# Performance work log

Measured on AMD Instinct MI355X. Metric: run time of the kernel, lower is better.

Reference implementation:

```python
"""Hybrid streaming-encoder residual block (Griffin-style parallel gated branches).

Inputs:
  x          (BATCH, SEQ, D_MODEL) float32 residual stream
  positions  (BATCH, SEQ) int32 frame positions (rotary angles and chunk ids)
  parameters stacked over a leading DEPTH axis
Output:
  (BATCH, SEQ, D_MODEL) float32

Per layer:
  h = RMSNorm_pre(x)
  [q|k|v|z_att|b|c|u|z_conv|g_att|g_conv] = h @ W_in   (single combined projection)
  branch A: differential attention (chunk-causal, partial rotary), per-head RMSNorm,
            * SiLU(z_att), projected to D_MODEL
  branch B: short gated conv  b * conv3_causal(c * u), * SiLU(z_conv), projected to D_MODEL
  m = sigmoid(g_att) * yA + sigmoid(g_conv) * yB
  x = x + RMSNorm_post(m @ W_out)
"""
import math
import jax, jax.numpy as jnp
from jax import lax
import numpy as np

D_MODEL = 1024
BATCH = 4
SEQ = 8192
DEPTH = 1

CHUNK = 64
Q_BLOCK = 128
ATT_HEADS = 4
ATT_HEAD_DIM = 64
ATT_V_DIM = 2 * ATT_HEAD_DIM
ATT_QK_WIDTH = 2 * ATT_HEADS * ATT_HEAD_DIM
ATT_WIDTH = ATT_HEADS * ATT_V_DIM
CONV_WIDTH = D_MODEL // 2
CONV_K = 3
ROPE_THETA = 500000.0
ROPE_DIM = ATT_HEAD_DIM // 4
NORM_EPS = 1e-6
SUBLN_EPS = 1e-5
N_BRANCH = 2
SPLIT_SIZES = (ATT_QK_WIDTH, ATT_QK_WIDTH, ATT_WIDTH, ATT_WIDTH,
               CONV_WIDTH, CONV_WIDTH, CONV_WIDTH, CONV_WIDTH,
               D_MODEL, D_MODEL)
IN_WIDTH = sum(SPLIT_SIZES)


def rmsnorm(x, w, eps):
    xf = x.astype(jnp.float32)
    xf = xf * lax.rsqrt(jnp.mean(xf * xf, axis=-1, keepdims=True) + eps)
    return (xf * w.astype(jnp.float32)).astype(x.dtype)


def partial_rotary(t, positions):
    half = ROPE_DIM // 2
    freqs = ROPE_THETA ** (-jnp.arange(0, ROPE_DIM, 2, dtype=jnp.float32) / ROPE_DIM)
    ang = positions.astype(jnp.float32)[..., None] * freqs
    cos = jnp.cos(ang)[:, :, None, :].astype(t.dtype)
    sin = jnp.sin(ang)[:, :, None, :].astype(t.dtype)
    t1, t2, rest = t[..., :half], t[..., half:ROPE_DIM], t[..., ROPE_DIM:]
    return jnp.concatenate([t1 * cos - t2 * sin, t2 * cos + t1 * sin, rest], axis=-1)


def diff_attention(q, k, v, positions, lam):
    b, s = q.shape[0], q.shape[1]
    nb = s // Q_BLOCK
    scale = 1.0 / math.sqrt(ATT_HEAD_DIM)
    k_chunk = positions // CHUNK
    q_blocks = jnp.moveaxis(q.reshape(b, nb, Q_BLOCK, 2 * ATT_HEADS, ATT_HEAD_DIM), 1, 0)
    p_blocks = jnp.moveaxis(positions.reshape(b, nb, Q_BLOCK), 1, 0)

    def one_block(args):
        qb, pb = args
        sc = jnp.einsum('bqhd,bkhd->bhqk', qb, k,
                        preferred_element_type=jnp.float32) * scale
        mask = k_chunk[:, None, None, :] <= (pb // CHUNK)[:, None, :, None]
        sc = jnp.where(mask, sc, jnp.finfo(jnp.float32).min)
        pr = jax.nn.softmax(sc, axis=-1).reshape(b, ATT_HEADS, 2, Q_BLOCK, s)
        a = pr[:, :, 0] - lam * pr[:, :, 1]
        return jnp.einsum('bhqk,bkhe->bqhe', a.astype(v.dtype), v)

    out = lax.map(one_block, (q_blocks, p_blocks))
    return jnp.moveaxis(out, 0, 1).reshape(b, s, ATT_HEADS, ATT_V_DIM)


def short_conv(u, w):
    return lax.conv_general_dilated(u, w.astype(u.dtype), window_strides=(1,),
                                    padding=[(CONV_K - 1, 0)],
                                    dimension_numbers=('NWC', 'WIO', 'NWC'),
                                    feature_group_count=CONV_WIDTH)


def setup_inputs(seed: int = 0) -> dict:
    key = jax.random.key(seed)
    ks = jax.random.split(key, 16)
    f32 = jnp.float32
    x = jax.random.normal(ks[0], (BATCH, SEQ, D_MODEL), f32)
    positions = jnp.broadcast_to(jnp.arange(SEQ, dtype=jnp.int32)[None, :], (BATCH, SEQ))
    pre_norm_w = 1.0 + 0.02 * jax.random.normal(ks[1], (DEPTH, D_MODEL), f32)
    w_in = jax.random.normal(ks[2], (DEPTH, D_MODEL, IN_WIDTH), f32) * D_MODEL ** -0.5
    merge_bias = 0.01 * jax.random.normal(ks[3], (DEPTH, N_BRANCH, D_MODEL), f32)
    lambda_q1 = 0.1 * jax.random.normal(ks[4], (DEPTH, ATT_HEAD_DIM), f32)
    lambda_k1 = 0.1 * jax.random.normal(ks[5], (DEPTH, ATT_HEAD_DIM), f32)
    lambda_q2 = 0.1 * jax.random.normal(ks[6], (DEPTH, ATT_HEAD_DIM), f32)
    lambda_k2 = 0.1 * jax.random.normal(ks[7], (DEPTH, ATT_HEAD_DIM), f32)
    subln_w = 1.0 + 0.02 * jax.random.normal(ks[8], (DEPTH, ATT_V_DIM), f32)
    w_att_out = jax.random.normal(ks[9], (DEPTH, ATT_WIDTH, D_MODEL), f32) * ATT_WIDTH ** -0.5
    conv_w = jax.random.normal(ks[10], (DEPTH, CONV_K, 1, CONV_WIDTH), f32) * CONV_K ** -0.5
    w_conv_out = jax.random.normal(ks[11], (DEPTH, CONV_WIDTH, D_MODEL), f32) * CONV_WIDTH ** -0.5
    w_out = jax.random.normal(ks[12], (DEPTH, D_MODEL, D_MODEL), f32) * D_MODEL ** -0.5
    post_norm_w = 1.0 + 0.02 * jax.random.normal(ks[13], (DEPTH, D_MODEL), f32)
    return {"x": x, "positions": positions, "pre_norm_w": pre_norm_w, "w_in": w_in,
            "merge_bias": merge_bias, "lambda_q1": lambda_q1, "lambda_k1": lambda_k1,
            "lambda_q2": lambda_q2, "lambda_k2": lambda_k2, "subln_w": subln_w,
            "w_att_out": w_att_out, "conv_w": conv_w, "w_conv_out": w_conv_out,
            "w_out": w_out, "post_norm_w": post_norm_w}


def reference(x, positions, pre_norm_w, w_in, merge_bias, lambda_q1, lambda_k1,
              lambda_q2, lambda_k2, subln_w, w_att_out, conv_w, w_conv_out,
              w_out, post_norm_w):
    b, s, _ = x.shape
    split_idx = list(np.cumsum(SPLIT_SIZES)[:-1])
    for layer in range(DEPTH):
        lambda_init = 0.8 - 0.6 * math.exp(-0.3 * layer)
        h = rmsnorm(x, pre_norm_w[layer], NORM_EPS)
        proj = h @ w_in[layer]
        (q, k, v, z_att, gb, gc, u, z_conv, g_att, g_conv) = jnp.split(proj, split_idx, axis=-1)

        q = partial_rotary(q.reshape(b, s, 2 * ATT_HEADS, ATT_HEAD_DIM), positions)
        k = partial_rotary(k.reshape(b, s, 2 * ATT_HEADS, ATT_HEAD_DIM), positions)
        v = v.reshape(b, s, ATT_HEADS, ATT_V_DIM)
        lam = (jnp.exp(jnp.sum(lambda_q1[layer].astype(jnp.float32) * lambda_k1[layer].astype(jnp.float32)))
               - jnp.exp(jnp.sum(lambda_q2[layer].astype(jnp.float32) * lambda_k2[layer].astype(jnp.float32)))
               + lambda_init)
        att = diff_attention(q, k, v, positions, lam)
        att = rmsnorm(att, subln_w[layer], SUBLN_EPS) * (1.0 - lambda_init)
        att = att.reshape(b, s, ATT_WIDTH) * jax.nn.silu(z_att)
        y_att = att @ w_att_out[layer]

        cv = gb * short_conv(gc * u, conv_w[layer])
        y_conv = (cv * jax.nn.silu(z_conv)) @ w_conv_out[layer]

        m = (jax.nn.sigmoid(g_att + merge_bias[layer, 0]) * y_att
             + jax.nn.sigmoid(g_conv + merge_bias[layer, 1]) * y_conv)
        x = x + rmsnorm(m @ w_out[layer], post_norm_w[layer], NORM_EPS)
    return x
```

## Files before the change

kernel.hip:

```cpp
#include <hip/hip_runtime.h>
#include <cstdio>
#include <cstdint>
namespace pg8 {
#define PG8_LAS __attribute__((address_space(3)))
typedef unsigned short bf16_t;
typedef short bf16x8 __attribute__((ext_vector_type(8)));
typedef float f32x4 __attribute__((ext_vector_type(4)));
typedef unsigned u32x4 __attribute__((ext_vector_type(4)));
constexpr int BM = 256, BK = 64, HALF = 128, HTB = HALF * BK * 2  , STAGE_BYTES = 8 * HTB, NXCD = 8, WGM = 8;

__host__ __device__ __forceinline__ int lds_byte(int r, int c) { const int st = (r >> 4) * 2 + (c >> 5), rr = r & 15, cc = c & 31, ob = rr * 64 + cc * 2; return st * 1024 + (ob ^ (((ob >> 9) & 1) << 5)); }
__host__ __device__ __forceinline__ void stage_rc(int b, int& R, int& C) { const int st = b / 1024, sb = b % 1024, swz = sb ^ (((sb >> 9) & 1) << 5); R = (st >> 1) * 16 + swz / 64; C = (st & 1) * 32 + (swz % 64) / 2; }
__host__ __device__ __forceinline__ int perm32(int rho) { const int n = rho >> 4, i = rho & 15; return 8 * (i >> 2) + 4 * n + (i & 3); }

struct Unit { int pm, pn; };
struct Gemm { const bf16_t* A; const bf16_t* Bt; int M, N, K; };

struct StaticOrder {
    int nM, nN, nwg, G, c;
    __host__ __device__ void init(int M, int N, int G_, int c_) { nM = M / BM; nN = N / BM; nwg = nM * nN; G = G_; c = c_; }
    __host__ __device__ bool next(int i, Unit& u) const {
        const long L = (long)i * G + c; if (L >= nwg) return false;
        int wgid = (int)L; { const int q = nwg / NXCD, r = nwg % NXCD, xcd = wgid % NXCD, off = wgid / NXCD; wgid = (xcd < r ? xcd * (q + 1) : r * (q + 1) + (xcd - r) * q) + off; }
        const int nig = WGM * nN, gid = wgid / nig, fm = gid * WGM, gsz = (nM - fm) < WGM ? (nM - fm) : WGM;
        u.pm = fm + ((wgid % nig) % gsz); u.pn = (wgid % nig) / gsz; return true;
    }
    __device__ __forceinline__ void a_ready(const Unit&) const {}
    __device__ __forceinline__ void done(const Unit&) const {}
};

__device__ __forceinline__ unsigned cvt_pk_bf16(float lo, float hi) { unsigned r; asm volatile("v_cvt_pk_bf16_f32 %0, %1, %2" : "=v"(r) : "v"(lo), "v"(hi)); return r; }
typedef float f32x2 __attribute__((ext_vector_type(2)));
__device__ __forceinline__ float bflo(unsigned w) { return __uint_as_float(w << 16); }
__device__ __forceinline__ float bfhi(unsigned w) { return __uint_as_float(w & 0xffff0000u); }
struct EpiProj {
    static constexpr bool PERM = true, AFTER_DRAIN = false;
    bf16_t* O; int ldc; const float* rot; float qscale;
    __device__ __forceinline__ bool keep(const Unit&) const { return false; }
    __device__ __forceinline__ void operator()(f32x4 (&acc)[2][2][4][2], const Unit& u, int wr, int wc, int fr, int fq) const {
        const int row0 = u.pm * BM + wr * 64 + fr, col0 = u.pn * BM + wc * 32 + 8 * fq;
        const bool rotw = (u.pn < 4) && !(wc & 1);
        const float sc = (u.pn < 2) ? qscale : 1.f;
        const float sgn = (fq == 0) ? -1.f : 1.f; const bool rl = fq < 2;
#pragma unroll
        for (int ai = 0; ai < 2; ++ai)
#pragma unroll
            for (int m = 0; m < 4; ++m) { const int row = row0 + ai * HALF + m * 16; bf16_t* rowp = O + (size_t)row * ldc + col0;
                f32x4 c0 = {1.f, 1.f, 1.f, 1.f}, c1 = c0, s0 = {0.f, 0.f, 0.f, 0.f}, s1 = s0;
                if (rotw) { const f32x4* rp = (const f32x4*)(rot + (size_t)row * 16); c0 = rp[0]; c1 = rp[1]; s0 = rp[2] * sgn; s1 = rp[3] * sgn; }
#pragma unroll
                for (int bj = 0; bj < 2; ++bj) { f32x4 v0 = acc[ai][bj][m][0], v1 = acc[ai][bj][m][1];
                    if (rotw) { f32x4 p0, p1;
#pragma unroll
                        for (int e = 0; e < 4; ++e) { p0[e] = __shfl_xor(v0[e], 16); p1[e] = __shfl_xor(v1[e], 16); }
                        if (rl) { v0 = v0 * c0 + p0 * s0; v1 = v1 * c1 + p1 * s1; } }
                    v0 = v0 * sc; v1 = v1 * sc; u32x4 w; w.x = cvt_pk_bf16(v0[0], v0[1]); w.y = cvt_pk_bf16(v0[2], v0[3]); w.z = cvt_pk_bf16(v1[0], v1[1]); w.w = cvt_pk_bf16(v1[2], v1[3]);
                    *(u32x4*)(rowp + bj * HALF) = w; } }
    }
};
struct EpiMerge {
    static constexpr bool PERM = true, AFTER_DRAIN = false;
    const bf16_t* proj; int ldp; const float* mbias; bf16_t* MB; int nMt;
    __device__ __forceinline__ bool keep(const Unit& u) const { return u.pm < nMt; }
    __device__ __forceinline__ void operator()(f32x4 (&acc)[2][2][4][2], const Unit& u, int wr, int wc, int fr, int fq) const {
        const bool second = u.pm >= nMt; const int pm = second ? u.pm - nMt : u.pm, pn = second ? u.pn - 4 : u.pn;
        const int row0 = pm * BM + wr * 64 + fr, col0 = pn * BM + wc * 32 + 8 * fq;
        f32x4 ba[2][2], bc[2][2];
#pragma unroll
        for (int bj = 0; bj < 2; ++bj)
#pragma unroll
            for (int n = 0; n < 2; ++n) { ba[bj][n] = *(const f32x4*)(mbias + col0 + bj * HALF + 4 * n); bc[bj][n] = *(const f32x4*)(mbias + 1024 + col0 + bj * HALF + 4 * n); }
#pragma unroll
        for (int ai = 0; ai < 2; ++ai)
#pragma unroll
            for (int m = 0; m < 4; ++m) { const int row = row0 + ai * HALF + m * 16; const bf16_t* pr = proj + (size_t)row * ldp + col0;
#pragma unroll
                for (int bj = 0; bj < 2; ++bj) {
                    const u32x4 ga = *(const u32x4*)(pr + 4096 + bj * HALF), gc = *(const u32x4*)(pr + 5120 + bj * HALF);
                    f32x4 xa0 = {bflo(ga.x), bfhi(ga.x), bflo(ga.y), bfhi(ga.y)}, xa1 = {bflo(ga.z), bfhi(ga.z), bflo(ga.w), bfhi(ga.w)};
                    f32x4 xc0 = {bflo(gc.x), bfhi(gc.x), bflo(gc.y), bfhi(gc.y)}, xc1 = {bflo(gc.z), bfhi(gc.z), bflo(gc.w), bfhi(gc.w)};
                    xa0 = xa0 + ba[bj][0]; xa1 = xa1 + ba[bj][1]; xc0 = xc0 + bc[bj][0]; xc1 = xc1 + bc[bj][1];
                    f32x4 f0, f1;
#pragma unroll
                    for (int e = 0; e < 4; ++e) {
                        const float ec0 = 1.f + __expf(fminf(-xc0[e], 80.f)), ec1 = 1.f + __expf(fminf(-xc1[e], 80.f));
                        if (!second) { const float ea0 = 1.f + __expf(fminf(-xa0[e], 80.f)), ea1 = 1.f + __expf(fminf(-xa1[e], 80.f));
                            f0[e] = ec0 * __builtin_amdgcn_rcpf(ea0); f1[e] = ec1 * __builtin_amdgcn_rcpf(ea1); }
                        else { f0[e] = __builtin_amdgcn_rcpf(ec0); f1[e] = __builtin_amdgcn_rcpf(ec1); } }
                    const f32x4 v0 = acc[ai][bj][m][0] * f0, v1 = acc[ai][bj][m][1] * f1;
                    if (!second) { acc[ai][bj][m][0] = v0; acc[ai][bj][m][1] = v1; }
                    else { u32x4 w; w.x = cvt_pk_bf16(v0[0], v0[1]); w.y = cvt_pk_bf16(v0[2], v0[3]); w.z = cvt_pk_bf16(v1[0], v1[1]); w.w = cvt_pk_bf16(v1[2], v1[3]);
                        *(u32x4*)(MB + (size_t)row * 1024 + col0 + bj * HALF) = w; } } }
    }
};
struct EpiOut {
    static constexpr bool PERM = true, AFTER_DRAIN = false;
    float* Y; float* ss; int M;
    __device__ __forceinline__ bool keep(const Unit&) const { return false; }
    __device__ __forceinline__ void operator()(f32x4 (&acc)[2][2][4][2], const Unit& u, int wr, int wc, int fr, int fq) const {
        const int row0 = u.pm * BM + wr * 64 + fr, col0 = u.pn * BM + wc * 32 + 8 * fq;
#pragma unroll
        for (int ai = 0; ai < 2; ++ai)
#pragma unroll
            for (int m = 0; m < 4; ++m) { const int row = row0 + ai * HALF + m * 16; float* yp = Y + (size_t)row * 1024 + col0; float q = 0.f;
#pragma unroll
                for (int bj = 0; bj < 2; ++bj) { const f32x4 v0 = acc[ai][bj][m][0], v1 = acc[ai][bj][m][1];
                    q += (v0[0] * v0[0] + v0[1] * v0[1]) + (v0[2] * v0[2] + v0[3] * v0[3]) + (v1[0] * v1[0] + v1[1] * v1[1]) + (v1[2] * v1[2] + v1[3] * v1[3]);
                    *(f32x4*)(yp + bj * HALF) = v0; *(f32x4*)(yp + bj * HALF + 4) = v1; }
                q += __shfl_xor(q, 16); q += __shfl_xor(q, 32);
                if (fq == 0) ss[(size_t)(u.pn * 4 + wc) * M + row] = q; }
// ... 85 lines not shown
            PG8_BAR; PG8_WAIT_L(0); PG8_MMA(1, 0, At, B0); PG8_BAR; PG8_SCHED;
            PG8_STAGE(PG8_SB(0, 1), b2 + hstep, voffB);
            PG8_WAIT_V(6); PG8_BAR; PG8_MMA(1, 1, At, B1); PG8_BAR;
            PG8_LDB(B0, 1, 0); PG8_SCHED; PG8_LDA(At, 1, 0); PG8_STAGE(PG8_SA(0, 1), a2 + hstep, voffA);
            PG8_WAIT_L(8); PG8_BAR; PG8_WAIT_L(0); PG8_MMA(0, 0, At, B0); PG8_BAR; PG8_SCHED;
            PG8_LDB(B1, 1, 1); PG8_STAGE(PG8_SB(1, 0), b3, voffB);
            PG8_BAR; PG8_WAIT_L(0); PG8_MMA(0, 1, At, B1); PG8_BAR;
            PG8_LDA(At, 1, 1); PG8_STAGE(PG8_SA(1, 0), a3, voffA);
            PG8_BAR; PG8_WAIT_L(0); PG8_MMA(1, 0, At, B0); PG8_BAR; PG8_SCHED;
            PG8_STAGE(PG8_SB(1, 1), b3 + hstep, voffB);
            PG8_WAIT_V(6); PG8_BAR; PG8_MMA(1, 1, At, B1); PG8_BAR;
            }
        }
        if constexpr (ALIGN_EPI) { if (wr == 0) PG8_BAR; }
        if constexpr (!Epi::AFTER_DRAIN) { E(acc, cur, wr, wc, fr, fq); S.done(cur); }
        if (!has_next) break;
        if (!E.keep(cur)) {
#pragma unroll
        for (int a = 0; a < 2; ++a)
#pragma unroll
            for (int b = 0; b < 2; ++b)
#pragma unroll
                for (int m = 0; m < 4; ++m)
#pragma unroll
                    for (int n = 0; n < 2; ++n) acc[a][b][m][n] = (f32x4){0.f, 0.f, 0.f, 0.f};
        }
        cur = nxt; cA = nA; cB = nB; ++ui;
        if constexpr (ALIGN_EPI) { if (wr == 1) PG8_BAR; }
    }
    PG8_WAIT_V(0);
    if constexpr (!ALIGN_EPI) { if (wr == 0) PG8_BAR; }
    PG8_BAR;
    if constexpr (Epi::AFTER_DRAIN) { E.fused(acc, cur, wr, wc, fr, fq, lds, wid, lane); S.done(cur); }
#undef PG8_SA
#undef PG8_SB
#undef PG8_STAGE
#undef PG8_LDA
#undef PG8_LDB
#undef PG8_MMA
#undef PG8_WAIT_V
#undef PG8_WAIT_L
#undef PG8_BAR
#undef PG8_SCHED
}
}
#include <hip/hip_bf16.h>
#include <cmath>
namespace attn_body {
using bf16=__hip_bfloat16;
using bf16x8=__attribute__((ext_vector_type(8)))short;
using s16x4=__attribute__((ext_vector_type(4)))short;
using f32x16=__attribute__((ext_vector_type(16)))float;
using u32x4=__attribute__((ext_vector_type(4)))unsigned;
constexpr int BATCH=4,NHEAD=16,SEQ=8192,D=64,PQ=6144,PO=1024;
constexpr int NW=8,QBLK=32,QB=QBLK*NW,KVBLK=64,NQB=SEQ/QB;
constexpr int ATTN_UNIT_ROWS=QB;
__device__ __forceinline__ int crow(int r,int hi){return (r&3)+8*(r>>2)+4*hi;}
#define SBAR() __builtin_amdgcn_sched_barrier(0)
__device__ __forceinline__ void gmask(f32x16&p0,f32x16&p1,const int*kc,int t,int qc,int hi){
  const float NEG=-INFINITY; const int*kp=kc+64*t+4*hi;
  #pragma unroll
  for(int g=0;g<4;++g){ const int4 a=*(const int4*)(kp+8*g), c=*(const int4*)(kp+8*g+32);
    if(a.x>qc)p0[4*g]=NEG; if(a.y>qc)p0[4*g+1]=NEG; if(a.z>qc)p0[4*g+2]=NEG; if(a.w>qc)p0[4*g+3]=NEG;
    if(c.x>qc)p1[4*g]=NEG; if(c.y>qc)p1[4*g+1]=NEG; if(c.z>qc)p1[4*g+2]=NEG; if(c.w>qc)p1[4*g+3]=NEG; }
}

constexpr int NSLOT=3, SLOTB=8192;
constexpr int LDS_K=0, LDS_V=NSLOT*SLOTB, LDS_WS=2*NSLOT*SLOTB, LDS_OST=LDS_WS+NW*64*4, LDS_BYTES=LDS_OST+NW*4096;
constexpr float C2=0.125f*1.4426950408889634f;
__device__ __forceinline__ void glds16(const void*gsrc,unsigned lds_dst){unsigned keep;
  asm volatile("s_mov_b32 %0, m0\n\ts_mov_b32 m0, %2\n\ts_nop 0\n\tglobal_load_lds_dwordx4 %1, off\n\ts_mov_b32 m0, %0":"=&s"(keep):"v"(gsrc),"s"(lds_dst):"memory");}
__device__ __forceinline__ float max3f(float a,float b,float c){float r;asm("v_max3_f32 %0, %1, %2, %3":"=v"(r):"v"(a),"v"(b),"v"(c));return r;}
__device__ __forceinline__ float max2f(float a,float b){float r;asm("v_max_f32_e32 %0, %1, %2":"=v"(r):"v"(a),"v"(b));return r;}
__device__ __forceinline__ float fadd_s(float a,float b){float r;asm("v_add_f32_e32 %0, %1, %2":"=v"(r):"v"(a),"v"(b));return r;}
__device__ __forceinline__ float fsub_s(float a,float b){float r;asm("v_sub_f32_e32 %0, %1, %2":"=v"(r):"v"(a),"v"(b));return r;}
typedef float f32x2_t __attribute__((ext_vector_type(2))); typedef __bf16 bf16x2_t __attribute__((ext_vector_type(2)));
__device__ __forceinline__ unsigned cvtpk_s(float lo,float hi){f32x2_t v={lo,hi};bf16x2_t b=__builtin_convertvector(v,bf16x2_t);return __builtin_bit_cast(unsigned,b);}
#define WAIT_BAR(N) asm volatile("s_waitcnt vmcnt(" #N ") lgkmcnt(0)\n\ts_barrier":::"memory")

__device__ __forceinline__ void qkt(f32x16&p0,f32x16&p1,const char*Kslot,const bf16x8*qr,const f32x16&negm,int r32,int hi){
  const char*kb=Kslot+hi*1024+r32*16;
  #pragma unroll
  for(int d0=0;d0<4;++d0){
    const bf16x8 b0=*reinterpret_cast<const bf16x8*>(kb+d0*2048);
    const bf16x8 b1=*reinterpret_cast<const bf16x8*>(kb+d0*2048+512);
    if(d0==0){p0=__builtin_amdgcn_mfma_f32_32x32x16_bf16(b0,qr[0],negm,0,0,0);p1=__builtin_amdgcn_mfma_f32_32x32x16_bf16(b1,qr[0],negm,0,0,0);}
    else{p0=__builtin_amdgcn_mfma_f32_32x32x16_bf16(b0,qr[d0],p0,0,0,0);p1=__builtin_amdgcn_mfma_f32_32x32x16_bf16(b1,qr[d0],p1,0,0,0);}}
}
typedef __attribute__((address_space(3))) const char* lds_cptr;
typedef short v4i16_t __attribute__((ext_vector_type(4)));
__device__ __forceinline__ void kload8(bf16x8*kf,lds_cptr kp){
  kf[0]=*(const __attribute__((address_space(3))) bf16x8*)(kp);      kf[1]=*(const __attribute__((address_space(3))) bf16x8*)(kp+512);
  kf[2]=*(const __attribute__((address_space(3))) bf16x8*)(kp+2048); kf[3]=*(const __attribute__((address_space(3))) bf16x8*)(kp+2560);
  kf[4]=*(const __attribute__((address_space(3))) bf16x8*)(kp+4096); kf[5]=*(const __attribute__((address_space(3))) bf16x8*)(kp+4608);
  kf[6]=*(const __attribute__((address_space(3))) bf16x8*)(kp+6144); kf[7]=*(const __attribute__((address_space(3))) bf16x8*)(kp+6656);
}
__device__ __forceinline__ void kload2(bf16x8*kf,lds_cptr kp,int j){ kf[2*j]=*(const __attribute__((address_space(3))) bf16x8*)(kp+j*2048); kf[2*j+1]=*(const __attribute__((address_space(3))) bf16x8*)(kp+j*2048+512); }
__device__ __forceinline__ s16x4 vtr(lds_cptr p){ return __builtin_bit_cast(s16x4,__builtin_amdgcn_ds_read_tr16_b64_v4i16((__attribute__((address_space(3))) v4i16_t*)p)); }
__device__ __forceinline__ float rowmax(const f32x16&p0,const f32x16&p1){
  float a=max3f(p0[0],p0[1],p1[0]),b=max3f(p0[2],p0[3],p1[1]);a=max3f(a,p1[2],p1[3]);
  #pragma unroll
  for(int r=4;r<16;r+=4){a=max3f(a,p0[r],p0[r+1]);b=max3f(b,p0[r+2],p0[r+3]);a=max3f(a,p1[r],p1[r+1]);b=max3f(b,p1[r+2],p1[r+3]);}
  const float m=max2f(a,b);
  auto rr=__builtin_amdgcn_permlane32_swap(__float_as_uint(m),__float_as_uint(m),false,false);
  return max2f(__uint_as_float(rr[0]),__uint_as_float(rr[1]));
}
__device__ __forceinline__ void pv(f32x16*o,int vb,bf16x8 pa0,bf16x8 pa1,bf16x8 pa2,bf16x8 pa3){
  #pragma unroll
  for(int d0=0;d0<2;++d0){s16x4 lo[4],hi[4];
    #pragma unroll
    for(int ks=0;ks<4;++ks){
      asm volatile("ds_read_b64_tr_b16 %0,%1 offset:%c2":"=&v"(lo[ks]):"v"(vb),"i"(d0*4096+ks*1024):"memory");
      asm volatile("ds_read_b64_tr_b16 %0,%1 offset:%c2":"=&v"(hi[ks]):"v"(vb),"i"(d0*4096+ks*1024+512):"memory");}
    asm volatile("s_waitcnt lgkmcnt(0)":::"memory");SBAR();
    #define PK(k) (bf16x8){lo[k][0],lo[k][1],lo[k][2],lo[k][3],hi[k][0],hi[k][1],hi[k][2],hi[k][3]}
    o[d0]=__builtin_amdgcn_mfma_f32_32x32x16_bf16(pa0,PK(0),o[d0],0,0,0);
    o[d0]=__builtin_amdgcn_mfma_f32_32x32x16_bf16(pa1,PK(1),o[d0],0,0,0);
    o[d0]=__builtin_amdgcn_mfma_f32_32x32x16_bf16(pa2,PK(2),o[d0],0,0,0);
    o[d0]=__builtin_amdgcn_mfma_f32_32x32x16_bf16(pa3,PK(3),o[d0],0,0,0);
    #undef PK
  }
}

#ifndef ATTN_STORE16
#define ATTN_STORE16(p,v) (*(u32x4*)(p)=(v))
#endif
template<int THRL> __device__ __forceinline__ void attn_unit(int b,int hh,int qb,const bf16*__restrict__ P,bf16*__restrict__ O,const int*__restrict__ kcT,const int*__restrict__ tmn,const int*__restrict__ tmx,char*shm){
  const int tid=threadIdx.x,lane=tid&63,r32=lane&31,hi=lane>>5; const int wid=__builtin_amdgcn_readfirstlane(tid>>6);
  const long rowbase=(long)b*SEQ; const int q0=qb*QB;
  const int jq=hh>>1;
  const bf16*Qw=P+(rowbase+q0+wid*QBLK)*PQ+jq*D;
  const bf16*Kh=P+rowbase*PQ+512+jq*D,*Vh=P+rowbase*PQ+1024+(jq>>1)*128+(hh&1)*D;
  const unsigned lds0=(unsigned)(uintptr_t)shm;
  float*wsf=(float*)(shm+LDS_WS)+wid*64;
  const bf16*ksrc=Kh+(long)lane*PQ+wid*8;
  const bf16*vsrc=Vh+(long)(16*(wid&3)+(lane>>2))*PQ+(wid>>2)*32+(lane&3)*8;
  const unsigned kdst=lds0+LDS_K+wid*1024, vdst=lds0+LDS_V+wid*1024;
  #define DMA_K(t,slot) glds16(ksrc+(long)(t)*KVBLK*PQ,(unsigned)__builtin_amdgcn_readfirstlane(kdst+(slot)))
  #define DMA_V(t,slot) glds16(vsrc+(long)(t)*KVBLK*PQ,(unsigned)__builtin_amdgcn_readfirstlane(vdst+(slot)))
  const int vb0=(int)(lds0+LDS_V)+((lane>>4)&1)*32+(lane&3)*8+(4*hi+((lane&15)>>2))*64;
  const char*Kbase=shm+LDS_K; bf16x8 kf[8];
  const lds_cptr shm3=(lds_cptr)shm; const lds_cptr kp0=shm3+LDS_K+hi*1024+r32*16; const lds_cptr vp0=shm3+LDS_V+((lane>>4)&1)*32+(lane&3)*8+(4*hi+((lane&15)>>2))*64;
  const int*kcb=kcT+rowbase; const int qc=kcb[q0+wid*QBLK+r32];
  int NT,NF; { const int*tn=tmn+b*128,*tx=tmx+b*128; int qmn=tn[4*qb],qmx=tx[4*qb];
    #pragma unroll
    for(int i=1;i<4;++i){qmn=min(qmn,tn[4*qb+i]);qmx=max(qmx,tx[4*qb+i]);}
    const unsigned long long f0=__ballot(tx[lane]>qmn),f1=__ballot(tx[lane+64]>qmn),l0=__ballot(tn[lane]<=qmx),l1=__ballot(tn[lane+64]<=qmx);
    NF=f0?__builtin_ctzll(f0):(f1?64+__builtin_ctzll(f1):128);
    const int last=l1?127-__builtin_clzll(l1):63-__builtin_clzll(l0|1ull);
    NT=last+1; NT+=NT&1; NT=NT<4?4:NT;
    NF=__builtin_amdgcn_readfirstlane(NF); NT=__builtin_amdgcn_readfirstlane(NT); }
  DMA_K(0,0);DMA_V(0,0);DMA_K(1,SLOTB);
  bf16x8 qr[4];
  #pragma unroll
  for(int d0=0;d0<4;++d0)qr[d0]=*reinterpret_cast<const bf16x8*>(&Qw[(long)r32*PQ+d0*16+hi*8]);
  float mhat=0.f,l_reg=0.f;f32x16 o[2];o[0]=f32x16{};o[1]=f32x16{};f32x16 negm=f32x16{};asm volatile("":"+v"(negm));
  const int qrel=wid*QBLK+r32;
  #define CMASK(P0,P1,t) do{ if((t)>=NF)gmask(P0,P1,kcb,(t),qc,hi); }while(0)
  bool resc=false;
  #define START(P0,P1) do{ const float rm=__builtin_fmaxf(rowmax(P0,P1),-128.f); resc=false; \
    { const float dl=rm; mhat=fadd_s(mhat,dl); \
      _Pragma("unroll") for(int r=0;r<16;++r){P0[r]=fsub_s(P0[r],dl);P1[r]=fsub_s(P1[r],dl);} \
      _Pragma("unroll") for(int r=0;r<16;++r)negm[r]=-mhat; asm volatile("":"+v"(negm)); } \
    _Pragma("unroll") for(int r=0;r<16;++r)P0[r]=__builtin_amdgcn_exp2f(P0[r]); }while(0)
  #define RESC() do{ if(resc){ asm volatile("s_waitcnt lgkmcnt(0)":::"memory"); \
      _Pragma("unroll") for(int d_=0;d_<2;++d_) _Pragma("unroll") for(int r=0;r<16;++r)o[d_][r]*=wsf[crow(r,hi)]; } }while(0)
  f32x16 pA0,pA1,pB0,pB1;
  int sl_prev=0,sl_cur=0,sl_next=SLOTB;
  #define ROT() do{sl_prev=sl_cur;sl_cur=sl_next;sl_next=(sl_next==(NSLOT-1)*SLOTB)?0:sl_next+SLOTB;}while(0)
  DMA_K(2,2*SLOTB);
  WAIT_BAR(3);
  qkt(pA0,pA1,Kbase,qr,negm,r32,hi);asm volatile("s_nop 15\n\ts_nop 7":"+v"(pA0),"+v"(pA1));CMASK(pA0,pA1,0);
  START(pA0,pA1);
  _Pragma("unroll") for(int r=0;r<16;++r)pA1[r]=__builtin_amdgcn_exp2f(pA1[r]);
  WAIT_BAR(0);
  DMA_K(3,0);DMA_V(1,SLOTB);
  ROT();
  kload8(kf,kp0+sl_cur);
  WAIT_BAR(2);
  s16x4 vlo[8],vhi[8]; u32x4 pw0,pw1,pw2,pw3;
  #define PKW(P,B) cvtpk_s(P[B],P[B+1])
  #define PAF(k) __builtin_bit_cast(bf16x8,pw##k)
  #define VFR(i) (bf16x8){vlo[i][0],vlo[i][1],vlo[i][2],vlo[i][3],vhi[i][0],vhi[i][1],vhi[i][2],vhi[i][3]}
  #define PIN(x) asm volatile("":"+v"(x))
  #define MX3(a,b,c) __builtin_fmaxf(__builtin_fmaxf((a),(b)),(c))
// ... 65 lines not shown
  #undef STEP
  #undef ENDW
  {auto rr=__builtin_amdgcn_permlane32_swap(__float_as_uint(l_reg),__float_as_uint(l_reg),false,false);l_reg=__uint_as_float(rr[0])+__uint_as_float(rr[1]);}
  if(hi==0)wsf[32+r32]=l_reg;asm volatile("s_waitcnt lgkmcnt(0)":::"memory");
  float rli[16];
  #pragma unroll
  for(int r=0;r<16;++r)rli[r]=__builtin_amdgcn_rcpf(wsf[32+crow(r,hi)]);
  bf16*Ow=O+(rowbase+q0+wid*QBLK)*PO+hh*D;
  { bf16*stg=(bf16*)(shm+LDS_OST)+wid*2048;
    #pragma unroll
    for(int r=0;r<16;++r){const int orow=crow(r,hi);
      #pragma unroll
      for(int d0=0;d0<2;++d0)stg[orow*64+d0*32+r32]=__float2bfloat16(o[d0][r]*rli[r]);}
    asm volatile("s_waitcnt lgkmcnt(0)":::"memory");
    #pragma unroll
    for(int i=0;i<4;++i){const int row=i*8+(lane>>3),ch=lane&7; const u32x4 v=*(const u32x4*)(stg+row*64+ch*8); ATTN_STORE16(Ow+(long)row*PO+ch*8,v);} }
  asm volatile("s_waitcnt lgkmcnt(0)\n\ts_barrier":::"memory");
  #undef DMA_K
  #undef DMA_V
  #undef CMASK
  #undef START
  #undef RESC
  #undef ROT
}
constexpr int ATTN_LDS_BYTES=LDS_BYTES;
struct AttnTensors { const bf16* P; bf16* O; const int* kcT; const int* tmn; const int* tmx; };
struct AttnUnit { int bh; int qb; };
struct StaticOrder {
  int vcu,G;
  __device__ __forceinline__ explicit StaticOrder(int grid,int block):vcu((grid%8==0)?(block%8)*(grid/8)+block/8:block),G(grid){}
  __device__ __forceinline__ bool next(int i,AttnUnit&u)const{ const int g=vcu+(i>>2)*G; if(g>=BATCH*NHEAD*8)return false; const int s=g&7,k=i&3; u.bh=g>>3; u.qb=(k==0)?s:(k==1)?15-s:(k==2)?16+s:31-s; return true; }
  __device__ __forceinline__ void a_ready(const AttnUnit&)const{}
  __device__ __forceinline__ void done(const AttnUnit&)const{}
};
template<class Sched,int THRL=8> __device__ __forceinline__ void attn_phase(char*lds,const AttnTensors&T,const Sched&S){
  AttnUnit u;
  for(int i=0;S.next(i,u);++i){ S.a_ready(u); attn_unit<THRL>(u.bh/NHEAD,u.bh%NHEAD,u.qb,T.P,T.O,T.kcT,T.tmn,T.tmx,lds); S.done(u); }
}
#undef SBAR
#undef WAIT_BAR
}
#include <hip/hip_cooperative_groups.h>
namespace cg = cooperative_groups;
#ifndef MK_N_LAUNCHES
#define MK_N_LAUNCHES 1
#endif
constexpr int NWAVES = 8, NPHASE = 7;
constexpr int BATCH = 4, SEQ = 8192, DMODEL = 1024, M = BATCH * SEQ, INW = 6144;
constexpr size_t MiB = 1u << 20;
constexpr size_t WS_KCT = 0, WS_TMN = 256 * 1024, WS_TMX = 320 * 1024;
constexpr size_t WS_WIN = 2 * MiB, WS_W2 = 14 * MiB, WS_WOUT = 16 * MiB;
constexpr size_t WS_ROT = 18 * MiB, WS_SS = 20 * MiB;
constexpr size_t WS_XN = 32 * MiB;
constexpr size_t WS_PROJ = 96 * MiB, WS_END = 480 * MiB;
constexpr int RING_BYTES = 131072, LDS_BYTES = 147456;

#define GAS __attribute__((address_space(1)))
#define LAS __attribute__((address_space(3)))
typedef unsigned short bf16;
typedef unsigned v4u __attribute__((ext_vector_type(4)));
typedef unsigned v2u __attribute__((ext_vector_type(2)));
typedef float f32x4 __attribute__((ext_vector_type(4)));
#define LDS_WAIT() asm volatile("s_waitcnt lgkmcnt(0)" ::: "memory")
__device__ __forceinline__ unsigned f2bf(float f) { unsigned u = __builtin_bit_cast(unsigned, f); return (u + 0x7fffu + ((u >> 16) & 1u)) >> 16; }
__device__ __forceinline__ unsigned pk2(float lo, float hi) { return f2bf(lo) | (f2bf(hi) << 16); }
__device__ __forceinline__ float blo(unsigned w) { return __uint_as_float(w << 16); }
__device__ __forceinline__ float bhi(unsigned w) { return __uint_as_float(w & 0xffff0000u); }
__device__ __forceinline__ float wave_sum(float v) {
#pragma unroll
    for (int o = 1; o < 64; o <<= 1) v += __shfl_xor(v, o);
    return v;
}
__device__ __forceinline__ float silu_f(float z) { return z * __builtin_amdgcn_rcpf(1.f + __expf(fminf(-z, 80.f))); }
__device__ __forceinline__ void p0_transpose_item(const float* W, int K, int N, bf16* WT, int row_off, LAS float* scr, int item, int lane) {
    const int nblk = N / 32, kb = item / nblk, nb = item % nblk, k0 = 64 * kb, n0 = 32 * nb;
#pragma unroll 8
    for (int i = 0; i < 32; ++i) { const int kk = 2 * i + (lane >> 5); scr[kk * 33 + (lane & 31)] = W[(size_t)(k0 + kk) * N + n0 + (lane & 31)]; }
    LDS_WAIT(); asm volatile("" ::: "memory");
    const int c = lane & 7;
#pragma unroll
    for (int j = 0; j < 4; ++j) { const int n = (lane >> 3) + 8 * j; const LAS float* s = scr + (8 * c) * 33 + n;
        v4u o; o.x = pk2(s[0 * 33], s[1 * 33]); o.y = pk2(s[2 * 33], s[3 * 33]); o.z = pk2(s[4 * 33], s[5 * 33]); o.w = pk2(s[6 * 33], s[7 * 33]);
        *(GAS v4u*)(WT + (size_t)(row_off + n0 + n) * K + k0 + 8 * c) = o; }
    LDS_WAIT(); asm volatile("" ::: "memory");
}

struct Args { const float* x; const int* pos; const float* pre_w; const float* w_in; const float* mbias; const float* lq1; const float* lk1; const float* lq2; const float* lk2;
              const float* subln; const float* w_att; const float* conv_w; const float* w_conv; const float* w_out; const float* post_w; float* out; unsigned char* ws; int ph_lo, ph_hi; };

__global__ void __launch_bounds__(NWAVES * 64, 2) fwd_megakernel(Args a) {
    extern __shared__ __attribute__((aligned(16))) unsigned char lds[];
    cg::grid_group grid = cg::this_grid();
    const int tid = threadIdx.x, lane = tid & 63, wave = __builtin_amdgcn_readfirstlane(tid >> 6);
    const int G = gridDim.x, bx = blockIdx.x;
    const int vcu = (G % 8 == 0) ? (bx % 8) * (G / 8) + bx / 8 : bx;
    const int gw = vcu * NWAVES + wave, NGW = G * NWAVES;
    unsigned char* ws = a.ws;
    int* kcT = (int*)(ws + WS_KCT); int* tmn = (int*)(ws + WS_TMN); int* tmx = (int*)(ws + WS_TMX);
    bf16* WinT = (bf16*)(ws + WS_WIN); bf16* W2T = (bf16*)(ws + WS_W2); bf16* WoutT = (bf16*)(ws + WS_WOUT);
    float* rot = (float*)(ws + WS_ROT); float* ss = (float*)(ws + WS_SS);
    bf16* XN = (bf16*)(ws + WS_XN); bf16* MB = XN; bf16* PROJ = (bf16*)(ws + WS_PROJ);
    bf16* OB = (bf16*)a.out; bf16* A2 = (bf16*)((unsigned char*)a.out + 64 * MiB);
    const int lo = a.ph_lo, hi = a.ph_hi;
#define IN(k) (lo <= (k) && (k) < hi)
#define SEAM(k) do { if (IN(k) && IN((k) + 1)) grid.sync(); } while (0)

    if (IN(0)) {
        LAS float* scr = (LAS float*)((LAS unsigned char*)lds + wave * 16384);
        constexpr int I_IN = (DMODEL / 64) * (INW / 32), I_A = (512 / 64) * (DMODEL / 32), I_O = (DMODEL / 64) * (DMODEL / 32), NITEMS = I_IN + 2 * I_A + I_O;
        for (int it = gw; it < NITEMS; it += NGW) {
            int r = it;
            if (r < I_IN) { p0_transpose_item(a.w_in, DMODEL, INW, WinT, 0, scr, r, lane); continue; } r -= I_IN;
            if (r < I_A) { p0_transpose_item(a.w_att, 512, DMODEL, W2T, 0, scr, r, lane); continue; } r -= I_A;
            if (r < I_A) { p0_transpose_item(a.w_conv, 512, DMODEL, W2T, 1024, scr, r, lane); continue; } r -= I_A;
            p0_transpose_item(a.w_out, DMODEL, DMODEL, WoutT, 0, scr, r, lane);
        }
        for (int m = gw; m < M; m += NGW) {
            const GAS f32x4* xr = (const GAS f32x4*)(a.x + (size_t)m * DMODEL) + lane; const GAS f32x4* wr4 = (const GAS f32x4*)a.pre_w + lane;
            f32x4 v[4]; float s = 0.f;
#pragma unroll
            for (int j = 0; j < 4; ++j) { v[j] = xr[64 * j]; s += (v[j].x * v[j].x + v[j].y * v[j].y) + (v[j].z * v[j].z + v[j].w * v[j].w); }
            const float rs = 1.f / sqrtf(wave_sum(s) * (1.f / DMODEL) + 1e-6f);
            GAS v2u* o8 = (GAS v2u*)(XN + (size_t)m * DMODEL) + lane;
#pragma unroll
            for (int j = 0; j < 4; ++j) { const f32x4 w = wr4[64 * j]; v2u o; o.x = pk2(v[j].x * rs * w.x, v[j].y * rs * w.y); o.y = pk2(v[j].z * rs * w.z, v[j].w * rs * w.w); o8[64 * j] = o; }
        }
        for (int it = gw * 64 + lane; it < M * 8; it += NGW * 64) {
            const int m = it >> 3, i = it & 7; const int p = a.pos[m];
            if (i == 0) kcT[m] = p >> 6;
            const float fr = (i == 0) ? 1.0f : (i == 1) ? 0.1939227432012558f : (i == 2) ? 0.03760603070259094f : (i == 3) ? 0.007292664609849453f : (i == 4) ? 0.0014142135623842478f
                           : (i == 5) ? 0.00027424818836152554f : (i == 6) ? 5.3182957344688475e-05f : 1.0313385246263351e-05f;
            const float ang = (float)p * fr;
            const double rev = (double)ang * 0.15915494309189535; const double fracd = rev - rint(rev);
            const float red = (float)(fracd * 6.283185307179586);
            rot[(size_t)m * 16 + i] = __cosf(red); rot[(size_t)m * 16 + 8 + i] = __sinf(red);
        }
        for (int t = gw; t < BATCH * 128; t += NGW) {
            int c = a.pos[t * 64 + lane] >> 6, mn = c, mx = c;
#pragma unroll
            for (int o = 1; o < 64; o <<= 1) { mn = min(mn, __shfl_xor(mn, o)); mx = max(mx, __shfl_xor(mx, o)); }
            if (lane == 0) { tmn[t] = mn; tmx[t] = mx; }
        }
    }
    SEAM(0);
    if (IN(1)) {
        pg8::Gemm g{XN, WinT, M, INW, DMODEL}; pg8::StaticOrder S; S.init(M, INW, G, bx);
        pg8::EpiProj E{PROJ, INW, rot, attn_body::C2};
        pg8::gemm_phase<pg8::EpiProj, pg8::StaticOrder, true, true>((LAS unsigned char*)lds, g, S, E);
    }
    SEAM(1);
    if (IN(2)) {
        for (int it = (gw * 64 + lane); it < M * 64; it += NGW * 64) {
            const int row = it >> 6, c8 = (it & 63) * 8, t = row & (SEQ - 1);
            const bf16* pr = PROJ + (size_t)row * INW + c8;
            const v4u gb = *(const GAS v4u*)(pr + 2048), zc = *(const GAS v4u*)(pr + 3584);
            const v4u g0 = *(const GAS v4u*)(pr + 2560), u0 = *(const GAS v4u*)(pr + 3072);
            v4u g1 = {0, 0, 0, 0}, u1 = g1, g2 = g1, u2 = g1;
            if (t >= 1) { g1 = *(const GAS v4u*)(pr - INW + 2560); u1 = *(const GAS v4u*)(pr - INW + 3072); }
            if (t >= 2) { g2 = *(const GAS v4u*)(pr - 2 * INW + 2560); u2 = *(const GAS v4u*)(pr - 2 * INW + 3072); }
            const f32x4 wa0 = *(const GAS f32x4*)(a.conv_w + c8), wa1 = *(const GAS f32x4*)(a.conv_w + c8 + 4);
            const f32x4 wb0 = *(const GAS f32x4*)(a.conv_w + 512 + c8), wb1 = *(const GAS f32x4*)(a.conv_w + 512 + c8 + 4);
            const f32x4 wc0 = *(const GAS f32x4*)(a.conv_w + 1024 + c8), wc1 = *(const GAS f32x4*)(a.conv_w + 1024 + c8 + 4);
            v4u o;
#pragma unroll
            for (int e = 0; e < 4; ++e) {
                const float wA0 = (e < 2) ? wa0[2 * e] : wa1[2 * e - 4], wA1 = (e < 2) ? wa0[2 * e + 1] : wa1[2 * e - 3];
                const float wB0 = (e < 2) ? wb0[2 * e] : wb1[2 * e - 4], wB1 = (e < 2) ? wb0[2 * e + 1] : wb1[2 * e - 3];
                const float wC0 = (e < 2) ? wc0[2 * e] : wc1[2 * e - 4], wC1 = (e < 2) ? wc0[2 * e + 1] : wc1[2 * e - 3];
                const float cl = wA0 * (blo(g2[e]) * blo(u2[e])) + wB0 * (blo(g1[e]) * blo(u1[e])) + wC0 * (blo(g0[e]) * blo(u0[e]));
                const float ch = wA1 * (bhi(g2[e]) * bhi(u2[e])) + wB1 * (bhi(g1[e]) * bhi(u1[e])) + wC1 * (bhi(g0[e]) * bhi(u0[e]));
                o[e] = pk2(blo(gb[e]) * cl * silu_f(blo(zc[e])), bhi(gb[e]) * ch * silu_f(bhi(zc[e])));
            }
            *(GAS v4u*)(A2 + (size_t)(M + row) * 512 + c8) = o;
        }
        const attn_body::AttnTensors AT{(const attn_body::bf16*)PROJ, (attn_body::bf16*)OB, kcT, tmn, tmx};
        const attn_body::StaticOrder S(G, bx);
        attn_body::attn_phase<attn_body::StaticOrder>((char*)lds, AT, S);
    }
    SEAM(2);
    if (IN(3)) {
        const float s1 = wave_sum(a.lq1[lane] * a.lk1[lane]), s2 = wave_sum(a.lq2[lane] * a.lk2[lane]);
        const float lam = expf(s1) - expf(s2) + 0.2f;
        const int h = lane >> 4, d0 = (lane & 15) * 8;
        const f32x4 sw0 = *(const GAS f32x4*)(a.subln + d0), sw1 = *(const GAS f32x4*)(a.subln + d0 + 4);
        for (int m = gw; m < M; m += NGW) {
            const bf16* op = OB + (size_t)m * 1024 + h * 256 + d0;
            const v4u o1 = *(const GAS v4u*)op, o2 = *(const GAS v4u*)(op + 128);
            const v4u z = *(const GAS v4u*)(PROJ + (size_t)m * INW + 1536 + h * 128 + d0);
            float d[8]; float q = 0.f;
#pragma unroll
            for (int e = 0; e < 4; ++e) { d[2 * e] = blo(o1[e]) - lam * blo(o2[e]); d[2 * e + 1] = bhi(o1[e]) - lam * bhi(o2[e]); q += d[2 * e] * d[2 * e] + d[2 * e + 1] * d[2 * e + 1]; }
            q += __shfl_xor(q, 1); q += __shfl_xor(q, 2); q += __shfl_xor(q, 4); q += __shfl_xor(q, 8);
            const float rs = 0.8f / sqrtf(q * (1.f / 128.f) + 1e-5f);
            v4u o;
#pragma unroll
            for (int e = 0; e < 4; ++e) { const float wl = (e < 2) ? sw0[2 * e] : sw1[2 * e - 4], wh = (e < 2) ? sw0[2 * e + 1] : sw1[2 * e - 3];
                o[e] = pk2(d[2 * e] * rs * wl * silu_f(blo(z[e])), d[2 * e + 1] * rs * wh * silu_f(bhi(z[e]))); }
            *(GAS v4u*)(A2 + (size_t)m * 512 + h * 128 + d0) = o;
        }
    }
    SEAM(3);
    if (IN(4)) {
        pg8::Gemm g{A2, W2T, 2 * M, 2048, 512}; pg8::PairOrder S; S.init(M, DMODEL, G, bx);
        pg8::EpiMerge E{PROJ, INW, a.mbias, MB, M / 256};
        pg8::gemm_phase<pg8::EpiMerge, pg8::PairOrder, true, true>((LAS unsigned char*)lds, g, S, E);
    }
    SEAM(4);
    if (IN(5)) {
        pg8::Gemm g{MB, WoutT, M, DMODEL, DMODEL}; pg8::StaticOrder S; S.init(M, DMODEL, G, bx);
        pg8::EpiOut E{a.out, ss, M};
        pg8::gemm_phase<pg8::EpiOut, pg8::StaticOrder, true, true>((LAS unsigned char*)lds, g, S, E);
    }
    SEAM(5);
    if (IN(6)) {
        const GAS f32x4* pw = (const GAS f32x4*)a.post_w + lane;
        for (int m = gw; m < M; m += NGW) {
            const float part = (lane < 16) ? ss[(size_t)lane * M + m] : 0.f;
            const float rs = 1.f / sqrtf(wave_sum(part) * (1.f / DMODEL) + 1e-6f);
            const GAS f32x4* xr = (const GAS f32x4*)(a.x + (size_t)m * DMODEL) + lane; GAS f32x4* yr = (GAS f32x4*)(a.out + (size_t)m * DMODEL) + lane;
#pragma unroll
            for (int j = 0; j < 4; ++j) { const f32x4 y = yr[64 * j], xv = xr[64 * j], w = pw[64 * j]; yr[64 * j] = xv + y * rs * w; }
        }
    }
#undef IN
#undef SEAM
}

extern "C" void kernel_launch(void* const* d_in, const int* in_sizes, int n_in, void* d_out, int out_size, void* d_ws, size_t ws_size, hipStream_t stream) {
    static int grid = 0;
    if (grid == 0) {
        if (n_in != 15 || in_sizes[0] != M * DMODEL || out_size != M * DMODEL || ws_size < WS_END) { fprintf(stderr, "kernel_launch: unexpected shapes (n_in %d, in0 %d, out %d, ws %zu)\n", n_in, n_in > 0 ? in_sizes[0] : -1, out_size, ws_size); grid = -1; return; }
        int dev = 0, cus = 0, per_cu = 0;
        hipGetDevice(&dev); hipDeviceGetAttribute(&cus, hipDeviceAttributeMultiprocessorCount, dev);
        if (hipFuncSetAttribute((const void*)fwd_megakernel, hipFuncAttributeMaxDynamicSharedMemorySize, LDS_BYTES) != hipSuccess) { fprintf(stderr, "kernel_launch: hipFuncSetAttribute failed\n"); grid = -1; return; }
        if (hipOccupancyMaxActiveBlocksPerMultiprocessor(&per_cu, (const void*)fwd_megakernel, NWAVES * 64, LDS_BYTES) != hipSuccess || per_cu < 1) { fprintf(stderr, "kernel_launch: occupancy query gave %d\n", per_cu); per_cu = 1; }
        (void)hipGetLastError();
        grid = cus * per_cu;
    }
    if (grid < 0) return;
    Args a{};
    a.x = (const float*)d_in[0]; a.pos = (const int*)d_in[1]; a.pre_w = (const float*)d_in[2]; a.w_in = (const float*)d_in[3]; a.mbias = (const float*)d_in[4];
    a.lq1 = (const float*)d_in[5]; a.lk1 = (const float*)d_in[6]; a.lq2 = (const float*)d_in[7]; a.lk2 = (const float*)d_in[8]; a.subln = (const float*)d_in[9];
    a.w_att = (const float*)d_in[10]; a.conv_w = (const float*)d_in[11]; a.w_conv = (const float*)d_in[12]; a.w_out = (const float*)d_in[13]; a.post_w = (const float*)d_in[14];
    a.out = (float*)d_out; a.ws = (unsigned char*)d_ws;
    for (int li = 0; li < MK_N_LAUNCHES; ++li) {
        a.ph_lo = (MK_N_LAUNCHES == 1) ? 0 : li; a.ph_hi = (MK_N_LAUNCHES == 1) ? NPHASE : li + 1;
        void* args[] = {&a};
        const hipError_t e = hipLaunchCooperativeKernel((const void*)fwd_megakernel, dim3(grid), dim3(NWAVES * 64), args, LDS_BYTES, stream);
        if (e != hipSuccess) { fprintf(stderr, "kernel_launch: cooperative launch %d failed: %s (grid %d)\n", li, hipGetErrorString(e), grid); break; }
    }
}
```

Before: 1.519 ms.

## Write q/k/v heads from projection epilogue into head-major contiguous buffer

The input-projection epilogue now writes the q, k and v columns (first 1536) into a separate head-major buffer laid out [batch][head-slot][seq][64]. The remaining columns go to a narrower projection buffer with row stride 4608. The attention phase reads Q/K/V with a 64-element row stride, so each head's K/V tiles become contiguous rather than strided by 6144 elements. This aims to improve load coalescing and cache locality in attention, at the cost of more complex epilogue addressing and scattered 64-byte store segments in the GEMM epilogue.

```diff
diff --git a/kernel.hip b/kernel.hip
--- a/kernel.hip
+++ b/kernel.hip
@@ -35,7 +35,7 @@
 __device__ __forceinline__ float bfhi(unsigned w) { return __uint_as_float(w & 0xffff0000u); }
 struct EpiProj {
     static constexpr bool PERM = true, AFTER_DRAIN = false;
-    bf16_t* O; int ldc; const float* rot; float qscale;
+    bf16_t* HB; bf16_t* PJ; int ldp; const float* rot; float qscale;
     __device__ __forceinline__ bool keep(const Unit&) const { return false; }
     __device__ __forceinline__ void operator()(f32x4 (&acc)[2][2][4][2], const Unit& u, int wr, int wc, int fr, int fq) const {
         const int row0 = u.pm * BM + wr * 64 + fr, col0 = u.pn * BM + wc * 32 + 8 * fq;
@@ -45,7 +45,9 @@
 #pragma unroll
         for (int ai = 0; ai < 2; ++ai)
 #pragma unroll
-            for (int m = 0; m < 4; ++m) { const int row = row0 + ai * HALF + m * 16; bf16_t* rowp = O + (size_t)row * ldc + col0;
+            for (int m = 0; m < 4; ++m) { const int row = row0 + ai * HALF + m * 16;
+                bf16_t* rowp = (u.pn < 6) ? HB + ((size_t)((row >> 13) * 24 + u.pn * 4 + (wc >> 1)) * 8192 + (row & 8191)) * 64 + (wc & 1) * 32 + 8 * fq : PJ + (size_t)row * ldp + col0 - 1536;
+                const int bjstep = (u.pn < 6) ? 2 * 8192 * 64 : HALF;
                 f32x4 c0 = {1.f, 1.f, 1.f, 1.f}, c1 = c0, s0 = {0.f, 0.f, 0.f, 0.f}, s1 = s0;
                 if (rotw) { const f32x4* rp = (const f32x4*)(rot + (size_t)row * 16); c0 = rp[0]; c1 = rp[1]; s0 = rp[2] * sgn; s1 = rp[3] * sgn; }
 #pragma unroll
@@ -55,7 +57,7 @@
                         for (int e = 0; e < 4; ++e) { p0[e] = __shfl_xor(v0[e], 16); p1[e] = __shfl_xor(v1[e], 16); }
                         if (rl) { v0 = v0 * c0 + p0 * s0; v1 = v1 * c1 + p1 * s1; } }
                     v0 = v0 * sc; v1 = v1 * sc; u32x4 w; w.x = cvt_pk_bf16(v0[0], v0[1]); w.y = cvt_pk_bf16(v0[2], v0[3]); w.z = cvt_pk_bf16(v1[0], v1[1]); w.w = cvt_pk_bf16(v1[2], v1[3]);
-                    *(u32x4*)(rowp + bj * HALF) = w; } }
+                    *(u32x4*)(rowp + bj * bjstep) = w; } }
     }
 };
 struct EpiMerge {
@@ -247,7 +249,7 @@
 using s16x4=__attribute__((ext_vector_type(4)))short;
 using f32x16=__attribute__((ext_vector_type(16)))float;
 using u32x4=__attribute__((ext_vector_type(4)))unsigned;
-constexpr int BATCH=4,NHEAD=16,SEQ=8192,D=64,PQ=6144,PO=1024;
+constexpr int BATCH=4,NHEAD=16,SEQ=8192,D=64,PQ=64,PO=1024;
 constexpr int NW=8,QBLK=32,QB=QBLK*NW,KVBLK=64,NQB=SEQ/QB;
 constexpr int ATTN_UNIT_ROWS=QB;
 __device__ __forceinline__ int crow(int r,int hi){return (r&3)+8*(r>>2)+4*hi;}
@@ -324,8 +326,8 @@
   const int tid=threadIdx.x,lane=tid&63,r32=lane&31,hi=lane>>5; const int wid=__builtin_amdgcn_readfirstlane(tid>>6);
   const long rowbase=(long)b*SEQ; const int q0=qb*QB;
   const int jq=hh>>1;
-  const bf16*Qw=P+(rowbase+q0+wid*QBLK)*PQ+jq*D;
-  const bf16*Kh=P+rowbase*PQ+512+jq*D,*Vh=P+rowbase*PQ+1024+(jq>>1)*128+(hh&1)*D;
+  const bf16*Qw=P+((long)(b*24+jq)*SEQ+q0+wid*QBLK)*PQ;
+  const bf16*Kh=P+(long)(b*24+8+jq)*SEQ*PQ,*Vh=P+(long)(b*24+16+(jq>>1)*2+(hh&1))*SEQ*PQ;
   const unsigned lds0=(unsigned)(uintptr_t)shm;
   float*wsf=(float*)(shm+LDS_WS)+wid*64;
   const bf16*ksrc=Kh+(long)lane*PQ+wid*8;
@@ -497,7 +499,8 @@
 constexpr size_t WS_WIN = 2 * MiB, WS_W2 = 14 * MiB, WS_WOUT = 16 * MiB;
 constexpr size_t WS_ROT = 18 * MiB, WS_SS = 20 * MiB;
 constexpr size_t WS_XN = 32 * MiB;
-constexpr size_t WS_PROJ = 96 * MiB, WS_END = 480 * MiB;
+constexpr size_t WS_HB = 96 * MiB, WS_PROJ = 192 * MiB, WS_END = 480 * MiB;
+constexpr int LDP = 4608;
 constexpr int RING_BYTES = 131072, LDS_BYTES = 147456;
 
 #define GAS __attribute__((address_space(1)))
@@ -544,7 +547,7 @@
     int* kcT = (int*)(ws + WS_KCT); int* tmn = (int*)(ws + WS_TMN); int* tmx = (int*)(ws + WS_TMX);
     bf16* WinT = (bf16*)(ws + WS_WIN); bf16* W2T = (bf16*)(ws + WS_W2); bf16* WoutT = (bf16*)(ws + WS_WOUT);
     float* rot = (float*)(ws + WS_ROT); float* ss = (float*)(ws + WS_SS);
-    bf16* XN = (bf16*)(ws + WS_XN); bf16* MB = XN; bf16* PROJ = (bf16*)(ws + WS_PROJ);
+    bf16* XN = (bf16*)(ws + WS_XN); bf16* MB = XN; bf16* PROJ = (bf16*)(ws + WS_PROJ) - 1536; bf16* HB = (bf16*)(ws + WS_HB);
     bf16* OB = (bf16*)a.out; bf16* A2 = (bf16*)((unsigned char*)a.out + 64 * MiB);
     const int lo = a.ph_lo, hi = a.ph_hi;
 #define IN(k) (lo <= (k) && (k) < hi)
@@ -590,19 +593,19 @@
     SEAM(0);
     if (IN(1)) {
         pg8::Gemm g{XN, WinT, M, INW, DMODEL}; pg8::StaticOrder S; S.init(M, INW, G, bx);
-        pg8::EpiProj E{PROJ, INW, rot, attn_body::C2};
+        pg8::EpiProj E{HB, PROJ + 1536, LDP, rot, attn_body::C2};
         pg8::gemm_phase<pg8::EpiProj, pg8::StaticOrder, true, true>((LAS unsigned char*)lds, g, S, E);
     }
     SEAM(1);
     if (IN(2)) {
         for (int it = (gw * 64 + lane); it < M * 64; it += NGW * 64) {
             const int row = it >> 6, c8 = (it & 63) * 8, t = row & (SEQ - 1);
-            const bf16* pr = PROJ + (size_t)row * INW + c8;
+            const bf16* pr = PROJ + (size_t)row * LDP + c8;
             const v4u gb = *(const GAS v4u*)(pr + 2048), zc = *(const GAS v4u*)(pr + 3584);
             const v4u g0 = *(const GAS v4u*)(pr + 2560), u0 = *(const GAS v4u*)(pr + 3072);
             v4u g1 = {0, 0, 0, 0}, u1 = g1, g2 = g1, u2 = g1;
-            if (t >= 1) { g1 = *(const GAS v4u*)(pr - INW + 2560); u1 = *(const GAS v4u*)(pr - INW + 3072); }
-            if (t >= 2) { g2 = *(const GAS v4u*)(pr - 2 * INW + 2560); u2 = *(const GAS v4u*)(pr - 2 * INW + 3072); }
+            if (t >= 1) { g1 = *(const GAS v4u*)(pr - LDP + 2560); u1 = *(const GAS v4u*)(pr - LDP + 3072); }
+            if (t >= 2) { g2 = *(const GAS v4u*)(pr - 2 * LDP + 2560); u2 = *(const GAS v4u*)(pr - 2 * LDP + 3072); }
             const f32x4 wa0 = *(const GAS f32x4*)(a.conv_w + c8), wa1 = *(const GAS f32x4*)(a.conv_w + c8 + 4);
             const f32x4 wb0 = *(const GAS f32x4*)(a.conv_w + 512 + c8), wb1 = *(const GAS f32x4*)(a.conv_w + 512 + c8 + 4);
             const f32x4 wc0 = *(const GAS f32x4*)(a.conv_w + 1024 + c8), wc1 = *(const GAS f32x4*)(a.conv_w + 1024 + c8 + 4);
@@ -618,7 +621,7 @@
             }
             *(GAS v4u*)(A2 + (size_t)(M + row) * 512 + c8) = o;
         }
-        const attn_body::AttnTensors AT{(const attn_body::bf16*)PROJ, (attn_body::bf16*)OB, kcT, tmn, tmx};
+        const attn_body::AttnTensors AT{(const attn_body::bf16*)HB, (attn_body::bf16*)OB, kcT, tmn, tmx};
         const attn_body::StaticOrder S(G, bx);
         attn_body::attn_phase<attn_body::StaticOrder>((char*)lds, AT, S);
     }
@@ -631,7 +634,7 @@
         for (int m = gw; m < M; m += NGW) {
             const bf16* op = OB + (size_t)m * 1024 + h * 256 + d0;
             const v4u o1 = *(const GAS v4u*)op, o2 = *(const GAS v4u*)(op + 128);
-            const v4u z = *(const GAS v4u*)(PROJ + (size_t)m * INW + 1536 + h * 128 + d0);
+            const v4u z = *(const GAS v4u*)(PROJ + (size_t)m * LDP + 1536 + h * 128 + d0);
             float d[8]; float q = 0.f;
 #pragma unroll
             for (int e = 0; e < 4; ++e) { d[2 * e] = blo(o1[e]) - lam * blo(o2[e]); d[2 * e + 1] = bhi(o1[e]) - lam * bhi(o2[e]); q += d[2 * e] * d[2 * e] + d[2 * e + 1] * d[2 * e + 1]; }
@@ -647,7 +650,7 @@
     SEAM(3);
     if (IN(4)) {
         pg8::Gemm g{A2, W2T, 2 * M, 2048, 512}; pg8::PairOrder S; S.init(M, DMODEL, G, bx);
-        pg8::EpiMerge E{PROJ, INW, a.mbias, MB, M / 256};
+        pg8::EpiMerge E{PROJ, LDP, a.mbias, MB, M / 256};
         pg8::gemm_phase<pg8::EpiMerge, pg8::PairOrder, true, true>((LAS unsigned char*)lds, g, S, E);
     }
     SEAM(4);
```

Result: no change. 1.515 ms (-0.3%).
